# Kernel tuning notes

Hardware: AMD Instinct MI355X
Metric: run time of the kernel (lower is better)

## Reference

```python
import jax
import jax.numpy as jnp
from jax import lax

D_MODEL = 1024
BATCH = 8
SEQ = 2048
DEPTH = 2

CHUNK = 64
N_META = 16
D_CONV = 512
CONV_WIDTH = 31
N_HEADS = 8
Q_LORA = 256
KV_LORA = 128
NOPE_DIM = 64
ROPE_DIM = 32
QK_DIM = NOPE_DIM + ROPE_DIM
V_DIM = 64
ROPE_THETA = 10000.0
Q_BLOCK = 128
N_IN = 2 * D_CONV + Q_LORA + KV_LORA + ROPE_DIM + 2 * D_MODEL
PEER_HEADS = 8
PEER_QDIM = 256
PEER_HALF = PEER_QDIM // 2
N_KEYS = 128
N_EXPERTS = N_KEYS * N_KEYS
PEER_TOPK = 16
PEER_BLOCK = 256

EPS = 1e-6
MASK_VALUE = -1e30
PAD_CHUNK = 2 ** 30


def _rmsnorm(x, g):
    xf = x.astype(jnp.float32)
    y = xf * lax.rsqrt(jnp.mean(xf * xf, axis=-1, keepdims=True) + EPS)
    return (y * g.astype(jnp.float32)).astype(x.dtype)


def _layernorm(x, g, b):
    xf = x.astype(jnp.float32)
    mu = jnp.mean(xf, axis=-1, keepdims=True)
    xc = xf - mu
    y = xc * lax.rsqrt(jnp.mean(xc * xc, axis=-1, keepdims=True) + EPS)
    return (y * g.astype(jnp.float32) + b.astype(jnp.float32)).astype(x.dtype)


def _rope_tables(length):
    pos = jnp.arange(length, dtype=jnp.float32)
    inv = 1.0 / (ROPE_THETA ** (jnp.arange(0, ROPE_DIM, 2, dtype=jnp.float32) / ROPE_DIM))
    ang = pos[:, None] * inv[None, :]
    ang = jnp.concatenate([ang, ang], axis=-1)
    return jnp.cos(ang), jnp.sin(ang)


def _apply_rope(x, cos, sin):
    half = ROPE_DIM // 2
    x1, x2 = x[..., :half], x[..., half:]
    rot = jnp.concatenate([-x2, x1], axis=-1)
    c = cos[None, :, None, :].astype(x.dtype)
    s = sin[None, :, None, :].astype(x.dtype)
    return x * c + rot * s


def _chunk_ids(length):
    p = jnp.arange(length, dtype=jnp.int32)
    return jnp.where(p < N_META, 0, 1 + (p - N_META) // CHUNK).astype(jnp.int32)


def _chunk_causal_attention(q, k, v, chunk):
    B, L, H, dk = q.shape
    dv = v.shape[-1]
    l_pad = -(-L // Q_BLOCK) * Q_BLOCK
    pad = l_pad - L
    padw = ((0, 0), (0, pad), (0, 0), (0, 0))
    q = jnp.pad(q, padw)
    k = jnp.pad(k, padw).astype(jnp.float32)
    v = jnp.pad(v, padw)
    cid = jnp.pad(chunk, (0, pad), constant_values=PAD_CHUNK)
    scale = dk ** -0.5

    def block(i):
        qs = lax.dynamic_slice_in_dim(q, i * Q_BLOCK, Q_BLOCK, axis=1).astype(jnp.float32)
        qc = lax.dynamic_slice_in_dim(cid, i * Q_BLOCK, Q_BLOCK)
        s = jnp.einsum('bqhd,bkhd->bhqk', qs, k) * scale
        mask = cid[None, :] <= qc[:, None]
        s = jnp.where(mask[None, None], s, MASK_VALUE)
        p = jax.nn.softmax(s, axis=-1)
        return jnp.einsum('bhqk,bkhd->bqhd', p, v.astype(jnp.float32)).astype(v.dtype)

    out = lax.map(block, jnp.arange(l_pad // Q_BLOCK))
    out = jnp.transpose(out, (1, 0, 2, 3, 4)).reshape(B, l_pad, H, dv)
    return out[:, :L]


def _causal_depthwise_conv(x, w, b):
    C = x.shape[-1]
    xp = jnp.pad(x, ((0, 0), (CONV_WIDTH - 1, 0), (0, 0)))
    y = lax.conv_general_dilated(xp, w[:, None, :].astype(x.dtype), window_strides=(1,),
                                 padding='VALID', dimension_numbers=('NWC', 'WIO', 'NWC'),
                                 feature_group_count=C)
    return y + b.astype(x.dtype)


def _mixer_block(x, mix_g, w_in, conv_w, conv_b, conv_ln_g, conv_ln_b, w_conv_out,
                 q_a_g, w_uq, kv_a_g, w_ukv, q_norm_g, k_norm_g, w_mla_out, w_out,
                 cos, sin, chunk):
    B, L, _ = x.shape
    h = _rmsnorm(x, mix_g)
    z = h @ w_in
    o0 = 2 * D_CONV
    o1 = o0 + Q_LORA
    o2 = o1 + KV_LORA
    o3 = o2 + ROPE_DIM
    conv_in, c_q, c_kv, k_rope, gate_logits = (z[..., :o0], z[..., o0:o1], z[..., o1:o2],
                                              z[..., o2:o3], z[..., o3:])

    u = conv_in[..., :D_CONV] * jax.nn.sigmoid(conv_in[..., D_CONV:])
    u = _causal_depthwise_conv(u, conv_w, conv_b)
    u = jax.nn.silu(_layernorm(u, conv_ln_g, conv_ln_b))
    y_conv = u @ w_conv_out

    q = (_rmsnorm(c_q, q_a_g) @ w_uq).reshape(B, L, N_HEADS, QK_DIM)
    kv = (_rmsnorm(c_kv, kv_a_g) @ w_ukv).reshape(B, L, N_HEADS, NOPE_DIM + V_DIM)
    k_nope, v = kv[..., :NOPE_DIM], kv[..., NOPE_DIM:]
    k_r = jnp.broadcast_to(k_rope[:, :, None, :], (B, L, N_HEADS, ROPE_DIM))
    k = jnp.concatenate([k_nope, k_r], axis=-1)
    q = _rmsnorm(q, q_norm_g)
    k = _rmsnorm(k, k_norm_g)
    q = jnp.concatenate([q[..., :NOPE_DIM], _apply_rope(q[..., NOPE_DIM:], cos, sin)], axis=-1)
    k = jnp.concatenate([k[..., :NOPE_DIM], _apply_rope(k[..., NOPE_DIM:], cos, sin)], axis=-1)
    o = _chunk_causal_attention(q, k, v, chunk).reshape(B, L, N_HEADS * V_DIM)
    y_mla = o @ w_mla_out

    gates = jax.nn.sigmoid(gate_logits)
    merged = gates[..., :D_MODEL] * y_conv + gates[..., D_MODEL:] * y_mla
    return x + merged @ w_out


def _peer(h, wq, keys, u_table, v_table):
    B, L, D = h.shape
    T = B * L
    hf = h.reshape(T, D)
    q = (hf @ wq).reshape(T, PEER_HEADS, 2, PEER_HALF)
    s = jnp.einsum('thpd,hpnd->thpn', q, keys)
    sv, si = lax.top_k(s, PEER_TOPK)
    cand = (sv[:, :, 0, :, None] + sv[:, :, 1, None, :]).reshape(T, PEER_HEADS, PEER_TOPK * PEER_TOPK)
    cidx = (si[:, :, 0, :, None] * N_KEYS + si[:, :, 1, None, :]).reshape(T, PEER_HEADS, PEER_TOPK * PEER_TOPK)
    top_s, top_pos = lax.top_k(cand, PEER_TOPK)
    eidx = jnp.take_along_axis(cidx, top_pos, axis=-1)
    gw = jax.nn.softmax(top_s.astype(jnp.float32), axis=-1).astype(h.dtype)
    eidx = eidx.reshape(T, PEER_HEADS * PEER_TOPK)
    gw = gw.reshape(T, PEER_HEADS * PEER_TOPK)

    t_pad = -(-T // PEER_BLOCK) * PEER_BLOCK
    pad = t_pad - T
    nb = t_pad // PEER_BLOCK
    xs = jnp.pad(hf, ((0, pad), (0, 0))).reshape(nb, PEER_BLOCK, D)
    ids = jnp.pad(eidx, ((0, pad), (0, 0))).reshape(nb, PEER_BLOCK, PEER_HEADS * PEER_TOPK)
    ws = jnp.pad(gw, ((0, pad), (0, 0))).reshape(nb, PEER_BLOCK, PEER_HEADS * PEER_TOPK)

    def block(args):
        xb, ib, wb = args
        a = jnp.einsum('ted,td->te', u_table[ib], xb)
        act = jax.nn.gelu(a) * wb
        return jnp.einsum('te,ted->td', act, v_table[ib])

    out = lax.map(block, (xs, ids, ws)).reshape(t_pad, D)[:T]
    return out.reshape(B, L, D)


def setup_inputs(seed: int = 0) -> dict:
    key = jax.random.key(seed)
    ks = jax.random.split(key, 24)
    f32 = jnp.float32

    def w(k, shape, fan_in):
        return jax.random.normal(k, shape, f32) * (fan_in ** -0.5)

    def gain(k, shape):
        return 1.0 + 0.02 * jax.random.normal(k, shape, f32)

    def bias(k, shape):
        return 0.02 * jax.random.normal(k, shape, f32)

    return {
        'x': jax.random.normal(ks[0], (BATCH, SEQ, D_MODEL), f32),
        'meta_tokens': jax.random.normal(ks[1], (N_META, D_MODEL), f32),
        'mix_norm_g': gain(ks[2], (DEPTH, D_MODEL)),
        'w_in': w(ks[3], (DEPTH, D_MODEL, N_IN), D_MODEL),
        'conv_w': w(ks[4], (DEPTH, CONV_WIDTH, D_CONV), CONV_WIDTH),
        'conv_b': bias(ks[5], (DEPTH, D_CONV)),
        'conv_ln_g': gain(ks[6], (DEPTH, D_CONV)),
        'conv_ln_b': bias(ks[7], (DEPTH, D_CONV)),
        'w_conv_out': w(ks[8], (DEPTH, D_CONV, D_MODEL), D_CONV),
        'q_a_norm_g': gain(ks[9], (DEPTH, Q_LORA)),
        'w_uq': w(ks[10], (DEPTH, Q_LORA, N_HEADS * QK_DIM), Q_LORA),
        'kv_a_norm_g': gain(ks[11], (DEPTH, KV_LORA)),
        'w_ukv': w(ks[12], (DEPTH, KV_LORA, N_HEADS * (NOPE_DIM + V_DIM)), KV_LORA),
        'q_norm_g': gain(ks[13], (DEPTH, QK_DIM)),
        'k_norm_g': gain(ks[14], (DEPTH, QK_DIM)),
        'w_mla_out': w(ks[15], (DEPTH, N_HEADS * V_DIM, D_MODEL), N_HEADS * V_DIM),
        'w_out': w(ks[16], (DEPTH, D_MODEL, D_MODEL), D_MODEL),
        'ffn_norm_g': gain(ks[17], (DEPTH, D_MODEL)),
        'peer_wq': w(ks[18], (DEPTH, D_MODEL, PEER_HEADS * PEER_QDIM), D_MODEL),
        'peer_keys': w(ks[19], (DEPTH, PEER_HEADS, 2, N_KEYS, PEER_HALF), PEER_HALF),
        'peer_u': w(ks[20], (DEPTH, N_EXPERTS, D_MODEL), D_MODEL),
        'peer_v': w(ks[21], (DEPTH, N_EXPERTS, D_MODEL), D_MODEL),
    }


def reference(x, meta_tokens, mix_norm_g, w_in, conv_w, conv_b, conv_ln_g, conv_ln_b,
              w_conv_out, q_a_norm_g, w_uq, kv_a_norm_g, w_ukv, q_norm_g, k_norm_g,
              w_mla_out, w_out, ffn_norm_g, peer_wq, peer_keys, peer_u, peer_v):
    B = x.shape[0]
    meta = jnp.broadcast_to(meta_tokens[None].astype(x.dtype), (B, N_META, D_MODEL))
    h = jnp.concatenate([meta, x], axis=1)
    L = h.shape[1]
    cos, sin = _rope_tables(L)
    chunk = _chunk_ids(L)
    for l in range(DEPTH):
        h = _mixer_block(h, mix_norm_g[l], w_in[l], conv_w[l], conv_b[l], conv_ln_g[l],
                         conv_ln_b[l], w_conv_out[l], q_a_norm_g[l], w_uq[l], kv_a_norm_g[l],
                         w_ukv[l], q_norm_g[l], k_norm_g[l], w_mla_out[l], w_out[l],
                         cos, sin, chunk)
        h = h + _peer(_rmsnorm(h, ffn_norm_g[l]), peer_wq[l], peer_keys[l], peer_u[l], peer_v[l])
    return h[:, N_META:]
```

## Files before the change

kernel.hip:

```cpp
#include <hip/hip_runtime.h>
#include <cstdio>
#include <cstdint>

#ifndef MK_PER_PHASE
#define MK_PER_PHASE 0
#endif

typedef unsigned short bf16;
typedef short bf16x8 __attribute__((ext_vector_type(8)));
typedef float f32x4 __attribute__((ext_vector_type(4)));
typedef unsigned u32x4 __attribute__((ext_vector_type(4)));
typedef unsigned u32x2 __attribute__((ext_vector_type(2)));
typedef __bf16 bf16x2 __attribute__((ext_vector_type(2)));

constexpr int NB = 8, SEQ = 2048, NMETA = 16, L = SEQ + NMETA, T = NB * L, D = 1024;
constexpr int DC = 512, CW = 31, NH = 8, QL = 256, KVL = 128, NOPE = 64, ROPE = 32, QK = 96, VD = 64;
constexpr int NIN = 3488, NINP = 3584;
constexpr int NEXP = 16384;
constexpr float EPS = 1e-6f;
constexpr int MT = T / 128;
static_assert(T % 128 == 0, "T tiles");

constexpr size_t al256(size_t x) { return (x + 255) & ~(size_t)255; }
constexpr size_t WS_CTL = 0;
// ... 192 lines not shown
        __builtin_amdgcn_global_load_lds((const unsigned*)(A + (size_t)(8 * pc + rr) * lda + kt * 64 + cch * 8), (LAS unsigned*)(stage + pc * 1024), 16, 0, 0);
        __builtin_amdgcn_global_load_lds((const unsigned*)(Bt + (size_t)(8 * pc + rr) * ldb + kt * 64 + cch * 8), (LAS unsigned*)(stage + 16384 + pc * 1024), 16, 0, 0); }
}
__device__ __forceinline__ void gemm_core(f32x4 (&acc)[2][8], const bf16* A, int lda, const bf16* Bt, int ldb, int K, unsigned char* lds, int tid) {
    const int wave = __builtin_amdgcn_readfirstlane(tid >> 6), lane = tid & 63;
    const int nk = K >> 6;
    gemm_stage_glds(A, lda, Bt, ldb, 0, lds, wave, lane);
    asm volatile("s_waitcnt vmcnt(0)" ::: "memory");
    __syncthreads();
    for (int kt = 0; kt < nk; ++kt) {
        const int cur = kt & 1;
        if (kt + 1 < nk) gemm_stage_glds(A, lda, Bt, ldb, kt + 1, lds + (cur ^ 1) * 32768, wave, lane);
        gemm_compute_stage(acc, lds + cur * 32768, lds + cur * 32768 + 16384, wave, lane);
        asm volatile("s_waitcnt vmcnt(0)" ::: "memory");
        __syncthreads();
    }
}
__device__ __forceinline__ void acc_zero(f32x4 (&acc)[2][8]) {
#pragma unroll
    for (int mi = 0; mi < 2; ++mi)
#pragma unroll
        for (int ni = 0; ni < 8; ++ni) acc[mi][ni] = (f32x4){0.f, 0.f, 0.f, 0.f};
}
__device__ __forceinline__ float rstd_from_ssq8(const float* ssq, int tok) {
    const f32x4 a = *(const f32x4*)(ssq + (size_t)tok * 8), b = *(const f32x4*)(ssq + (size_t)tok * 8 + 4);
    const float s = ((a.x + a.y) + (a.z + a.w)) + ((b.x + b.y) + (b.z + b.w));
    return rsqrt_(s * (1.0f / 1024.0f) + EPS);
}

__device__ __forceinline__ int src_col(int mode, int np) {
    if (mode == 0) return np;
    if (mode == 2) { const int h = np >> 7, j = np & 127; return j < 96 ? h * 96 + j : -1; }
    if (np < 1024) { const int cblk = np >> 7, j = np & 127; return j < 64 ? 64 * cblk + j : 512 + 64 * cblk + (j - 64); }
    if (np < 1408) return np;
    if (np < 1536) { const int j = np - 1408; return j < 32 ? 1408 + j : -1; }
    return 1440 + (np - 1536);
}
__device__ __forceinline__ void p0_transpose_item(const float* W, int K, int N, bf16* Wt, int mode, const float* g, int item, float* scr, int lane) {
    const int nblk_k = K / 64, nb = item / nblk_k, kb = item % nblk_k, k0 = 64 * kb, n0 = 32 * nb;
    const int n = src_col(mode, n0 + (lane & 31));
    float wv[32], gv[32];
#pragma unroll
    for (int i = 0; i < 32; ++i) { const int kk = 2 * i + (lane >> 5); wv[i] = n >= 0 ? W[(size_t)(k0 + kk) * N + n] : 0.f; gv[i] = g ? g[k0 + kk] : 1.f; }
#pragma unroll
    for (int i = 0; i < 32; ++i) { const int kk = 2 * i + (lane >> 5); scr[kk * 33 + (lane & 31)] = wv[i] * gv[i]; }
    __builtin_amdgcn_s_waitcnt(0xC07F); asm volatile("" ::: "memory");
    const int cch = lane & 7;
#pragma unroll
    for (int j = 0; j < 4; ++j) { const int nl = (lane >> 3) + 8 * j; const float* s = scr + (8 * cch) * 33 + nl;
        u32x4 o; o.x = pk2(s[0 * 33], s[1 * 33]); o.y = pk2(s[2 * 33], s[3 * 33]); o.z = pk2(s[4 * 33], s[5 * 33]); o.w = pk2(s[6 * 33], s[7 * 33]);
        *(u32x4*)(Wt + (size_t)(n0 + nl) * K + k0 + 8 * cch) = o; }
    __builtin_amdgcn_s_waitcnt(0xC07F); asm volatile("" ::: "memory");
}
struct WDesc { int in_idx, K, N, Np, mode, g_idx; size_t off; };
__device__ __forceinline__ void phase_prologue(const Ctx& c0) {
    Ctx c = reopaque(c0);
    const int gw = c.vb * 4 + c.wave, NGW = c.G * 4;
    float* scr = (float*)(c.lds + c.wave * 8704);
    const WDesc wd[7] = {
        {3, 1024, NIN, NINP, 1, 2, 0}, {8, 512, 1024, 1024, 0, -1, OFF_WCO}, {10, 256, 768, 1024, 2, 9, OFF_WUQ}, {12, 128, 1024, 1024, 0, 11, OFF_WUKV},
        {15, 512, 1024, 1024, 0, -1, OFF_WMLA}, {16, 1024, 1024, 1024, 0, -1, OFF_WOUT}, {18, 1024, 2048, 2048, 0, 17, OFF_WPQ}};
    constexpr int ITEMS_PER_LAYER = (1024 / 64) * (NINP / 32) + (512 / 64) * 32 + (256 / 64) * 32 + (128 / 64) * 32 + (512 / 64) * 32 + (1024 / 64) * 32 + (1024 / 64) * 64;
    for (int it = gw; it < 2 * ITEMS_PER_LAYER; it += NGW) {
        const int l = it >= ITEMS_PER_LAYER ? 1 : 0; int r = it - l * ITEMS_PER_LAYER;
        const float* W = nullptr; const float* g = nullptr; bf16* Wt = nullptr; int K = 64, N = 32, mode = 0, rr = 0;
#pragma unroll
        for (int m = 0; m < 7; ++m) {
            const int items = (wd[m].K / 64) * (wd[m].Np / 32);
            if (r >= 0 && r < items) { K = wd[m].K; N = wd[m].N; mode = wd[m].mode; rr = r;
                W = c.in[wd[m].in_idx] + (size_t)l * wd[m].K * wd[m].N; g = wd[m].g_idx >= 0 ? c.in[wd[m].g_idx >= 0 ? wd[m].g_idx : 0] + (size_t)l * wd[m].K : nullptr;
                Wt = (bf16*)(c.ws + WS_WIN + l * SZ_WLAYER + wd[m].off); }
            r -= items;
        }
        p0_transpose_item(W, K, N, Wt, mode, g, rr, scr, c.lane);
    }
    const int gt = c.vb * NTHREADS + c.tid, NGT = c.G * NTHREADS;
    for (int l = 0; l < 2; ++l) {
        const float* src = c.in[19] + (size_t)l * 262144; bf16* dst = (bf16*)(c.ws + WS_WIN + l * SZ_WLAYER + OFF_KEYS);
        for (int i = gt; i < 262144 / 8; i += NGT) { const f32x4 a = *(const f32x4*)(src + i * 8), b = *(const f32x4*)(src + i * 8 + 4);
            u32x4 o; o.x = pk2(a.x, a.y); o.y = pk2(a.z, a.w); o.z = pk2(b.x, b.y); o.w = pk2(b.z, b.w); *(u32x4*)(dst + i * 8) = o; }
    }
    for (int l = 0; l < 2; ++l)
        for (int uv = 0; uv < 2; ++uv) {
            const float* src = c.in[20 + uv] + (size_t)l * NEXP * 1024; unsigned char* dst = c.ws + WS_TAB + (size_t)(l * 2 + uv) * SZ_TAB;
            f32x4 g4[4];
#pragma unroll
            for (int j = 0; j < 4; ++j) { const float sc = uv == 0 ? U_SCALE : TAB_SCALE; g4[j] = (f32x4){sc, sc, sc, sc}; if (uv == 0) g4[j] = g4[j] * *(const f32x4*)(c.in[17] + l * 1024 + 256 * j + 4 * c.lane); }
            for (int row = gw; row < NEXP; row += 2 * NGW) {
                const float* sp = src + (size_t)row * 1024 + 4 * c.lane; const int row2 = row + NGW; const bool two = row2 < NEXP;
                const float* sp2 = src + (size_t)(two ? row2 : row) * 1024 + 4 * c.lane;
                f32x4 a[4], b[4];
#pragma unroll
                for (int j = 0; j < 4; ++j) { a[j] = *(const f32x4*)(sp + 256 * j); b[j] = *(const f32x4*)(sp2 + 256 * j); }
#pragma unroll
                for (int j = 0; j < 4; ++j) { const f32x4 v = a[j] * g4[j];
                    if (uv == 0) *(unsigned short*)(dst + (size_t)row * 512 + 128 * j + 2 * c.lane) = (unsigned short)pack_i4x4(v);
                    else *(unsigned short*)(dst + (size_t)row * 512 + 128 * j + 2 * c.lane) = pack_fp4x4(v); }
                if (two) {
#pragma unroll
                    for (int j = 0; j < 4; ++j) { const f32x4 v = b[j] * g4[j];
                        if (uv == 0) *(unsigned short*)(dst + (size_t)row2 * 512 + 128 * j + 2 * c.lane) = (unsigned short)pack_i4x4(v);
                        else *(unsigned short*)(dst + (size_t)row2 * 512 + 128 * j + 2 * c.lane) = pack_fp4x4(v); } }
            }
        }
    { float* rope = WSP(float, WS_ROPE);
      for (int i = gt; i < L * 16; i += NGT) { const int pos = i >> 4, j = i & 15;
          const float inv = 1.0f / __builtin_exp2f((float)j * 0.8304820237218406f);
          const float angf = (float)pos * inv; const double ang = (double)angf;
          const double nq = __builtin_rint(ang * 0.63661977236758134308);
          double rr = __builtin_fma(-nq, 1.57079632679489655800e+00, ang); rr = __builtin_fma(-nq, 6.12323399573676603587e-17, rr);
          const double r2 = rr * rr;
          double sp = -1.0 / 1307674368000.0; sp = sp * r2 + 1.0 / 6227020800.0; sp = sp * r2 - 1.0 / 39916800.0; sp = sp * r2 + 1.0 / 362880.0; sp = sp * r2 - 1.0 / 5040.0; sp = sp * r2 + 1.0 / 120.0; sp = sp * r2 - 1.0 / 6.0; sp = sp * r2 * rr + rr;
          double cp = 1.0 / 87178291200.0; cp = cp * r2 - 1.0 / 479001600.0; cp = cp * r2 + 1.0 / 3628800.0; cp = cp * r2 - 1.0 / 40320.0; cp = cp * r2 + 1.0 / 720.0; cp = cp * r2 - 1.0 / 24.0; cp = cp * r2 + 0.5; cp = 1.0 - cp * r2;
          const int qd = ((int)nq) & 3;
          const double cv = qd == 0 ? cp : qd == 1 ? -sp : qd == 2 ? -cp : sp;
          const double sv_ = qd == 0 ? sp : qd == 1 ? cp : qd == 2 ? -sp : -cp;
          rope[2 * i] = (float)cv; rope[2 * i + 1] = (float)sv_; } }
    { bf16* hb = WSP(bf16, WS_HB); float* ssq = WSP(float, WS_SSQ);
      for (int t0_ = gw; t0_ < T; t0_ += 4 * NGW) {
          f32x4 v[4][4];
#pragma unroll
          for (int i = 0; i < 4; ++i) { const int t = t0_ + i * NGW < T ? t0_ + i * NGW : t0_; const int b = t / L, pos = t % L;
              const float* src = pos < NMETA ? c.in[1] + (size_t)pos * D : c.in[0] + ((size_t)b * SEQ + (pos - NMETA)) * D;
#pragma unroll
              for (int j = 0; j < 4; ++j) v[i][j] = *(const f32x4*)(src + j * 256 + c.lane * 4); }
#pragma unroll
          for (int i = 0; i < 4; ++i) { const int t = t0_ + i * NGW;
              if (t < T) { float s = 0.f;
#pragma unroll
                  for (int j = 0; j < 4; ++j) { const f32x4 x = v[i][j]; u32x2 o; o.x = pk2(x.x, x.y); o.y = pk2(x.z, x.w); *(u32x2*)(hb + (size_t)t * D + j * 256 + c.lane * 4) = o;
                      s += (x.x * x.x + x.y * x.y) + (x.z * x.z + x.w * x.w); }
                  s = wave_sum(s);
                  if (c.lane < 8) ssq[(size_t)t * 8 + c.lane] = c.lane == 0 ? s : 0.f; } }
      } }
}

__device__ __forceinline__ void phase_A(const Ctx& c0, int l) {
    Ctx c = reopaque(c0);
    const bf16* hb = WSP(bf16, WS_HB); const bf16* Wt = (const bf16*)(c.ws + WS_WIN + l * SZ_WLAYER);
    const float* ssq = WSP(float, WS_SSQ);
    bf16* uglu = WSP(bf16, WS_UGLU); bf16* cq = WSP(bf16, WS_CQ); bf16* ckv = WSP(bf16, WS_CKV); float* krope = WSP(float, WS_KROPE);
    float* ssqq = WSP(float, WS_SSQQ); float* ssqkv = WSP(float, WS_SSQKV); bf16* gates = WSP(bf16, WS_GATES);
    constexpr int NT = NINP / 128;
    const int r = c.lane & 15, q = c.lane >> 4;
    const int xcd = c.vb / (c.G / 8), lb = c.vb % (c.G / 8), xm = xcd & 1, xn = xcd >> 1;
    const int m_lo = xm ? (MT + 1) / 2 : 0, m_cnt = xm ? MT / 2 : (MT + 1) / 2;
    for (int j = lb; j < m_cnt * 7; j += c.G / 8) {
        const int mt = m_lo + j / 7, nt = xn * 7 + j % 7;
        f32x4 acc[2][8]; acc_zero(acc);
        gemm_core(acc, hb + (size_t)mt * 128 * D, D, Wt + (size_t)nt * 128 * D, D, D, c.lds, c.tid);
#pragma unroll
        for (int mi = 0; mi < 2; ++mi) {
            const int tok = mt * 128 + 32 * c.wave + 16 * mi + r;
            const float rs = rstd_from_ssq8(ssq, tok);
            if (nt < 8) {
#pragma unroll
                for (int ni = 0; ni < 4; ++ni) { const f32x4 v = acc[mi][ni] * rs, g = acc[mi][ni + 4] * rs;
                    u32x2 o; o.x = pk2(v.x * sigmoidf_(g.x), v.y * sigmoidf_(g.y)); o.y = pk2(v.z * sigmoidf_(g.z), v.w * sigmoidf_(g.w));
                    *(u32x2*)(uglu + (size_t)tok * DC + nt * 64 + 16 * ni + 4 * q) = o; }
            } else if (nt < 11) {
                bf16* dst = nt < 10 ? cq + (size_t)tok * QL + (nt - 8) * 128 : ckv + (size_t)tok * KVL;
                float ss = 0.f;
#pragma unroll
                for (int ni = 0; ni < 8; ++ni) { const f32x4 v = acc[mi][ni] * rs; ss += (v.x * v.x + v.y * v.y) + (v.z * v.z + v.w * v.w);
                    u32x2 o; o.x = pk2(v.x, v.y); o.y = pk2(v.z, v.w); *(u32x2*)(dst + 16 * ni + 4 * q) = o; }
                ss = quad_sum(ss);
                if (q == 0) { if (nt < 10) ssqq[(size_t)tok * 2 + (nt - 8)] = ss; else ssqkv[tok] = ss; }
            } else if (nt == 11) {
#pragma unroll
                for (int ni = 0; ni < 2; ++ni) *(f32x4*)(krope + (size_t)tok * 32 + 16 * ni + 4 * q) = acc[mi][ni] * rs;
            } else {
#pragma unroll
                for (int ni = 0; ni < 8; ++ni) { const f32x4 v = acc[mi][ni] * rs;
                    u32x2 o; o.x = pk2(sigmoidf_(v.x), sigmoidf_(v.y)); o.y = pk2(sigmoidf_(v.z), sigmoidf_(v.w));
                    *(u32x2*)(gates + (size_t)tok * 2048 + (nt - 12) * 128 + 16 * ni + 4 * q) = o; }
            }
        }
    }
}

__device__ __forceinline__ void phaseB_q_item(Ctx& c, int l, int mt, int head) {
    const bf16* cq = WSP(bf16, WS_CQ); const bf16* Wt = (const bf16*)(c.ws + WS_WIN + l * SZ_WLAYER + OFF_WUQ);
    const float* ssqq = WSP(float, WS_SSQQ); const float* rope = WSP(float, WS_ROPE); const float* qg = c.in[13] + l * QK; bf16* Qb = WSP(bf16, WS_Q);
    const int r = c.lane & 15, q = c.lane >> 4;
    f32x4 acc[2][8]; acc_zero(acc);
// ... 496 lines not shown
        for (int k = 0; k < 16; ++k) { s[k] = fast_exp2((s[k] - mx) * 1.4426950409f); sum += s[k]; }
        const float inv = 1.0f / sum;
        typedef unsigned long long u64;
        u64 hlo = 0ull, hhi = 0ull;
#pragma unroll
        for (int k = 0; k < 16; ++k) { const int sl = e[k] >> 10; if (sl < 8) hlo += 1ull << (8 * sl); else hhi += 1ull << (8 * (sl - 8)); }
        u64 ilo = hlo, ihi = hhi;
#pragma unroll
        for (int d = 1; d < 8; d <<= 1) { const u64 a_ = __shfl_up(ilo, d, 8), b_ = __shfl_up(ihi, d, 8); if ((tid & 7) >= d) { ilo += a_; ihi += b_; } }
        const u64 tlo = __shfl(ilo, 7, 8), thi = __shfl(ihi, 7, 8);
        const u64 ones = 0x0101010101010101ull;
        const u64 inlo = tlo * ones, inhi = thi * ones + (inlo >> 56) * ones;
        const u64 stlo = inlo - tlo, sthi = inhi - thi;
        u64 rlo = stlo + (ilo - hlo), rhi = sthi + (ihi - hhi);
        const int tokn = th >> 3;
#pragma unroll
        for (int k = 0; k < 16; ++k) { const int sl = e[k] >> 10; int pos;
            if (sl < 8) { pos = (int)((rlo >> (8 * sl)) & 255ull); rlo += 1ull << (8 * sl); } else { pos = (int)((rhi >> (8 * (sl - 8))) & 255ull); rhi += 1ull << (8 * (sl - 8)); }
            eidx[(size_t)tokn * 128 + pos] = e[k]; gw[(size_t)tokn * 128 + pos] = s[k] * inv; }
        if ((tid & 7) == 0) { u64* sp = (u64*)(stb + (size_t)tokn * 16); sp[0] = stlo; sp[1] = sthi; }
        __builtin_amdgcn_s_waitcnt(0xC07F); asm volatile("" ::: "memory");
    }
}

typedef float f32x2 __attribute__((ext_vector_type(2)));
constexpr int G2_WSTRIDE = 14336, G2_MAXTOK = 9;
__device__ __forceinline__ float fp8dot4(unsigned w, unsigned x01, unsigned x23, float acc) {
    const bf16x2 lo = __builtin_amdgcn_cvt_scalef32_pk_bf16_fp8(w, 1.0f, false), hi = __builtin_amdgcn_cvt_scalef32_pk_bf16_fp8(w, 1.0f, true);
    acc = __builtin_amdgcn_fdot2_f32_bf16(lo, __builtin_bit_cast(bf16x2, x01), acc, false);
    return __builtin_amdgcn_fdot2_f32_bf16(hi, __builtin_bit_cast(bf16x2, x23), acc, false);
}
__device__ __forceinline__ float reduce8_transposed(const float (&p)[8], int lane) {
    float s[4];
#pragma unroll
    for (int k = 0; k < 4; ++k) { auto r = __builtin_amdgcn_permlane32_swap(__float_as_uint(p[k]), __float_as_uint(p[k + 4]), false, false); s[k] = __uint_as_float(r[0]) + __uint_as_float(r[1]); }
    float t[2];
#pragma unroll
    for (int k = 0; k < 2; ++k) { auto r = __builtin_amdgcn_permlane16_swap(__float_as_uint(s[k]), __float_as_uint(s[k + 2]), false, false); t[k] = __uint_as_float(r[0]) + __uint_as_float(r[1]); }
    const float u0 = t[0] + dpp<0x128>(t[0]), u1 = t[1] + dpp<0x128>(t[1]);
    float r = (lane & 8) ? u1 : u0;
    r += dpp<0xB1>(r); r += dpp<0x4E>(r); r += dpp<0x141>(r);
    return r;
}
typedef int i32x4 __attribute__((ext_vector_type(4)));
typedef _Float16 h2 __attribute__((ext_vector_type(2)));
__device__ __forceinline__ void fp4fma8(h2 (&acc)[8], int o, unsigned w, h2 a2) {
    acc[o] = __builtin_elementwise_fma(a2, __builtin_bit_cast(h2, __builtin_amdgcn_cvt_scalef32_pk_f16_fp4(w, 1.0f, 0)), acc[o]);
    acc[o + 1] = __builtin_elementwise_fma(a2, __builtin_bit_cast(h2, __builtin_amdgcn_cvt_scalef32_pk_f16_fp4(w, 1.0f, 1)), acc[o + 1]);
    acc[o + 2] = __builtin_elementwise_fma(a2, __builtin_bit_cast(h2, __builtin_amdgcn_cvt_scalef32_pk_f16_fp4(w, 1.0f, 2)), acc[o + 2]);
    acc[o + 3] = __builtin_elementwise_fma(a2, __builtin_bit_cast(h2, __builtin_amdgcn_cvt_scalef32_pk_f16_fp4(w, 1.0f, 3)), acc[o + 3]);
}
__device__ __forceinline__ void g2_u_chunk(u32x2 (&u)[8], const unsigned char* U, const int* pe_next, const float* pw_c, float* act_c, const u32x2 xq, float rs, int lane) {
    const i32x4 e0 = *(const i32x4*)pe_next, e1 = *(const i32x4*)(pe_next + 4);
    const int en[8] = {e0.x, e0.y, e0.z, e0.w, e1.x, e1.y, e1.z, e1.w};
    float p[8];
#pragma unroll
    for (int k = 0; k < 8; k += 2) {
        int d0 = __builtin_amdgcn_sdot8((int)u[k].x, (int)xq.x, 0, false), d1 = __builtin_amdgcn_sdot8((int)u[k + 1].x, (int)xq.x, 0, false);
        d0 = __builtin_amdgcn_sdot8((int)u[k].y, (int)xq.y, d0, false); d1 = __builtin_amdgcn_sdot8((int)u[k + 1].y, (int)xq.y, d1, false);
        p[k] = (float)d0; p[k + 1] = (float)d1;
        asm volatile("" : "+v"(p[k]), "+v"(p[k + 1]));
        u[k] = *(const u32x2*)(U + (size_t)__builtin_amdgcn_readfirstlane(en[k]) * 512 + lane * 8);
        u[k + 1] = *(const u32x2*)(U + (size_t)__builtin_amdgcn_readfirstlane(en[k + 1]) * 512 + lane * 8);
    }
    const float a = reduce8_transposed(p, lane);
    const int row = (lane >> 3) & 7;
    if ((lane & 7) == 0) { const _Float16 hv = (_Float16)(gelu_tanh(a * rs) * pw_c[row]); act_c[row] = __builtin_bit_cast(float, (h2){hv, hv}); }
}
__device__ __forceinline__ void g2_v_chunk(u32x2 (&v)[8], const unsigned char* V, const int* pe_next, const float* act_c, h2 (&acc)[8], int lane) {
    const i32x4 e0 = *(const i32x4*)pe_next, e1 = *(const i32x4*)(pe_next + 4);
    const int en[8] = {e0.x, e0.y, e0.z, e0.w, e1.x, e1.y, e1.z, e1.w};
    const f32x4 a0 = *(const f32x4*)act_c, a1 = *(const f32x4*)(act_c + 4);
    const float av[8] = {a0.x, a0.y, a0.z, a0.w, a1.x, a1.y, a1.z, a1.w};
#pragma unroll
    for (int k = 0; k < 8; k += 2) {
        const h2 a2 = __builtin_bit_cast(h2, av[k]), b2 = __builtin_bit_cast(h2, av[k + 1]);
        fp4fma8(acc, 0, v[k].x, a2); fp4fma8(acc, 4, v[k].y, a2);
        fp4fma8(acc, 0, v[k + 1].x, b2); fp4fma8(acc, 4, v[k + 1].y, b2);
        asm volatile("" : "+v"(acc[0]), "+v"(acc[1]), "+v"(acc[2]), "+v"(acc[3]), "+v"(acc[4]), "+v"(acc[5]), "+v"(acc[6]), "+v"(acc[7]));
        v[k] = *(const u32x2*)(V + (size_t)__builtin_amdgcn_readfirstlane(en[k]) * 512 + lane * 8);
        v[k + 1] = *(const u32x2*)(V + (size_t)__builtin_amdgcn_readfirstlane(en[k + 1]) * 512 + lane * 8);
    }
}
__device__ __forceinline__ void g2_finish_token(Ctx& c, int l, int tok, const f32x2 (&acc)[8], int lane) {
    float* h = WSP(float, WS_H); bf16* hbw = WSP(bf16, WS_HB); float* ssqw = WSP(float, WS_SSQ);
    float* hp = h + (size_t)tok * D + lane * 16;
    f32x4 r0 = *(const f32x4*)hp, r1 = *(const f32x4*)(hp + 4), r2 = *(const f32x4*)(hp + 8), r3 = *(const f32x4*)(hp + 12);
    r0 += (f32x4){acc[0].x, acc[0].y, acc[1].x, acc[1].y}; r1 += (f32x4){acc[2].x, acc[2].y, acc[3].x, acc[3].y};
    r2 += (f32x4){acc[4].x, acc[4].y, acc[5].x, acc[5].y}; r3 += (f32x4){acc[6].x, acc[6].y, acc[7].x, acc[7].y};
    if (l == 0) {
        *(f32x4*)hp = r0; *(f32x4*)(hp + 4) = r1; *(f32x4*)(hp + 8) = r2; *(f32x4*)(hp + 12) = r3;
        u32x4 o0, o1; o0.x = pk2(r0.x, r0.y); o0.y = pk2(r0.z, r0.w); o0.z = pk2(r1.x, r1.y); o0.w = pk2(r1.z, r1.w);
        o1.x = pk2(r2.x, r2.y); o1.y = pk2(r2.z, r2.w); o1.z = pk2(r3.x, r3.y); o1.w = pk2(r3.z, r3.w);
        *(u32x4*)(hbw + (size_t)tok * D + lane * 16) = o0; *(u32x4*)(hbw + (size_t)tok * D + lane * 16 + 8) = o1;
        float ss = (r0.x * r0.x + r0.y * r0.y) + (r0.z * r0.z + r0.w * r0.w) + (r1.x * r1.x + r1.y * r1.y) + (r1.z * r1.z + r1.w * r1.w)
                 + (r2.x * r2.x + r2.y * r2.y) + (r2.z * r2.z + r2.w * r2.w) + (r3.x * r3.x + r3.y * r3.y) + (r3.z * r3.z + r3.w * r3.w);
        ss = wave_sum_dpp(ss);
        if (lane < 8) ssqw[(size_t)tok * 8 + lane] = lane == 0 ? ss : 0.f;
    } else {
        const int b = tok / L, pos = tok - b * L;
        if (pos >= NMETA) { float* op = c.out + ((size_t)b * SEQ + (pos - NMETA)) * D + lane * 16;
            *(f32x4*)op = r0; *(f32x4*)(op + 4) = r1; *(f32x4*)(op + 8) = r2; *(f32x4*)(op + 12) = r3; }
    }
}
__device__ __forceinline__ void phase_G2(const Ctx& c0, int l) {
    Ctx c = reopaque(c0);
    const bf16* hb = WSP(bf16, WS_HB); const float* ssq = WSP(float, WS_SSQ); const int* pe = WSP(int, WS_EIDX); const float* pw = WSP(float, WS_GW);
    const unsigned char* U = c.ws + WS_TAB + (size_t)(l * 2) * SZ_TAB; const unsigned char* V = c.ws + WS_TAB + (size_t)(l * 2 + 1) * SZ_TAB;
    const int lane = c.lane, wave = c.wave;
    const int gw = c.vb * 4 + wave, t0 = l == 1 ? gw * 8 + NMETA * ((gw >> 8) + 1) : gw * 8;
    const bool has_x = l == 0 && (c.vb & 3) == 0; const int tx = T - 128 + (c.vb >> 2);
    unsigned char* wl = c.lds + wave * G2_WSTRIDE;
    int* pe_l = (int*)wl; float* pw_l = (float*)(wl + 4608); float* act_l = (float*)(wl + 9216);
#pragma unroll
    for (int j = 0; j < G2_MAXTOK; ++j) { const int tok = j < 8 ? t0 + j : (has_x ? tx : t0);
        pe_l[j * 128 + lane] = pe[(size_t)tok * 128 + lane]; pe_l[j * 128 + 64 + lane] = pe[(size_t)tok * 128 + 64 + lane];
        pw_l[j * 128 + lane] = pw[(size_t)tok * 128 + lane]; pw_l[j * 128 + 64 + lane] = pw[(size_t)tok * 128 + 64 + lane]; }
    const int xlo = has_x ? 4 * wave : 16, xhi = has_x ? 4 * wave + 4 : 16;
    {
        u32x2 xq[G2_MAXTOK]; float rs[G2_MAXTOK];
#pragma unroll
        for (int j = 0; j < G2_MAXTOK; ++j) { const int tok = j < 8 ? t0 + j : (has_x ? tx : t0);
            const u32x4 lo = *(const u32x4*)(hb + (size_t)tok * D + lane * 16), hi = *(const u32x4*)(hb + (size_t)tok * D + lane * 16 + 8);
            const float sx = rstd_from_ssq8(ssq, tok) * X_SCALE;
            const f32x4 f0 = (f32x4){bf_lo(lo.x), bf_hi(lo.x), bf_lo(lo.y), bf_hi(lo.y)} * sx, f1 = (f32x4){bf_lo(lo.z), bf_hi(lo.z), bf_lo(lo.w), bf_hi(lo.w)} * sx;
            const f32x4 f2 = (f32x4){bf_lo(hi.x), bf_hi(hi.x), bf_lo(hi.y), bf_hi(hi.y)} * sx, f3 = (f32x4){bf_lo(hi.z), bf_hi(hi.z), bf_lo(hi.w), bf_hi(hi.w)} * sx;
            xq[j].x = pack_i4x4(f0) | (pack_i4x4(f1) << 16); xq[j].y = pack_i4x4(f2) | (pack_i4x4(f3) << 16);
            rs[j] = 1.0f / (X_SCALE * U_SCALE); }
        u32x2 u[8];
#pragma unroll
        for (int k = 0; k < 8; ++k) u[k] = *(const u32x2*)(U + (size_t)__builtin_amdgcn_readfirstlane(pe_l[k]) * 512 + lane * 8);
#pragma unroll 1
        for (int ch = 0; ch < 16; ++ch) {
            const int cn = ch < 15 ? ch + 1 : 0;
            const bool x_here = ch >= xlo && ch < xhi;
#pragma unroll
            for (int j = 0; j < 8; ++j) {
                const int* pe_next = j < 7 ? pe_l + (j + 1) * 128 + ch * 8 : (x_here ? pe_l + 8 * 128 + ch * 8 : pe_l + cn * 8);
                g2_u_chunk(u, U, pe_next, pw_l + j * 128 + ch * 8, act_l + j * 128 + ch * 8, xq[j], rs[j], lane); }
            if (x_here) g2_u_chunk(u, U, pe_l + cn * 8, pw_l + 8 * 128 + ch * 8, act_l + 8 * 128 + ch * 8, xq[8], rs[8], lane);
        }
    }
    h2 acc[G2_MAXTOK][8];
#pragma unroll
    for (int j = 0; j < G2_MAXTOK; ++j)
#pragma unroll
        for (int i = 0; i < 8; ++i) acc[j][i] = (h2){(_Float16)0.f, (_Float16)0.f};
    {
        u32x2 v[8];
#pragma unroll
        for (int k = 0; k < 8; ++k) v[k] = *(const u32x2*)(V + (size_t)__builtin_amdgcn_readfirstlane(pe_l[k]) * 512 + lane * 8);
#pragma unroll 1
        for (int ch = 0; ch < 16; ++ch) {
            const int cn = ch < 15 ? ch + 1 : 0;
            const bool x_here = ch >= xlo && ch < xhi;
#pragma unroll
            for (int j = 0; j < 8; ++j) {
                const int* pe_next = j < 7 ? pe_l + (j + 1) * 128 + ch * 8 : (x_here ? pe_l + 8 * 128 + ch * 8 : pe_l + cn * 8);
                g2_v_chunk(v, V, pe_next, act_l + j * 128 + ch * 8, acc[j], lane); }
            if (x_here) g2_v_chunk(v, V, pe_l + cn * 8, act_l + 8 * 128 + ch * 8, acc[8], lane);
        }
    }
#pragma unroll
    for (int j = 0; j < 8; ++j) { f32x2 af[8];
#pragma unroll
        for (int i = 0; i < 8; ++i) af[i] = (f32x2){(float)acc[j][i].x, (float)acc[j][i].y} * TAB_INV;
        g2_finish_token(c, l, t0 + j, af, lane); }
    f32x2 accx[8];
#pragma unroll
    for (int i = 0; i < 8; ++i) accx[i] = (f32x2){(float)acc[8][i].x, (float)acc[8][i].y} * TAB_INV;
    __syncthreads();
    if (has_x) {
        f32x2* part = (f32x2*)(c.lds + wave * G2_WSTRIDE);
#pragma unroll
        for (int i = 0; i < 8; ++i) part[i * 64 + lane] = accx[i];
    }
    __syncthreads();
    if (has_x && wave == 0) {
        f32x2 tot[8];
#pragma unroll
        for (int i = 0; i < 8; ++i) { tot[i] = accx[i];
#pragma unroll
            for (int w = 1; w < 4; ++w) tot[i] += ((const f32x2*)(c.lds + w * G2_WSTRIDE))[i * 64 + lane]; }
        g2_finish_token(c, l, tx, tot, lane);
    }
    __syncthreads();
}

struct Args { const float* in[22]; float* out; unsigned char* ws; int ph_lo, ph_hi; };
constexpr int N_PHASES = 17;

__global__ void __launch_bounds__(NTHREADS, 2) fwd_kernel(Args args) {
    extern __shared__ __attribute__((aligned(16))) unsigned char lds_raw[];
    Ctx c;
#pragma unroll
    for (int i = 0; i < 22; ++i) c.in[i] = args.in[i];
    c.out = args.out; c.ws = args.ws; c.lds = lds_raw;
    c.tid = threadIdx.x; c.lane = c.tid & 63; c.wave = __builtin_amdgcn_readfirstlane(c.tid >> 6);
    c.G = gridDim.x; { const int bx = blockIdx.x; c.vb = (c.G % 8 == 0) ? (bx % 8) * (c.G / 8) + bx / 8 : bx; }
    volatile unsigned* misc = (volatile unsigned*)(c.lds + LDS_MISC);
    if (c.tid < 16) misc[c.tid] = 0u;
    __syncthreads();
    const int lo = args.ph_lo, hi = args.ph_hi;
    const bool multi = (hi - lo) > 1;
    XcdBarrier bar; bar.bar = WSP(unsigned, WS_CTL) + CW_BAR; bar.x = 0; bar.st = misc;
    if (multi) bar = xcd_barrier_post(WSP(unsigned, WS_CTL) + CW_BAR, misc);
#define IN_(k) (lo <= (k) && (k) < hi)
#define SEAM_(k) do { if ((k) + 1 < hi) xcd_barrier(bar); } while (0)
    if (IN_(0)) { phase_prologue(c); SEAM_(0); }
#pragma unroll 1
    for (int l = 0; l < 2; ++l) {
        const int p0 = 1 + 8 * l;
        if (IN_(p0 + 0)) { phase_A(c, l); SEAM_(p0 + 0); }
        if (IN_(p0 + 1)) { phase_B(c, l); SEAM_(p0 + 1); }
        if (IN_(p0 + 2)) { phase_C(c, l); SEAM_(p0 + 2); }
        if (IN_(p0 + 3)) { phase_D(c, l); SEAM_(p0 + 3); }
        if (IN_(p0 + 4)) { phase_E(c, l); SEAM_(p0 + 4); }
        if (IN_(p0 + 5)) { phase_F(c, l); SEAM_(p0 + 5); }
        if (IN_(p0 + 6)) { phase_F3(c, l); if (p0 + 7 < hi) { asm volatile("s_waitcnt vmcnt(0)" ::: "memory"); __syncthreads(); } }
        if (IN_(p0 + 7)) { phase_G2(c, l); SEAM_(p0 + 7); }
    }
}

extern "C" void kernel_launch(void* const* d_in, const int* in_sizes, int n_in, void* d_out, int out_size, void* d_ws, size_t ws_size, hipStream_t stream) {
    static int grid = 0;
    if (grid == 0) {
        if (n_in != 22 || out_size != NB * SEQ * D || ws_size < WS_END) { fprintf(stderr, "kernel_launch: unexpected shapes (n_in %d out %d ws %zu need %zu)\n", n_in, out_size, ws_size, (size_t)WS_END); grid = -1; return; }
        int dev = 0, cus = 0, per_cu = 0;
        hipGetDevice(&dev); hipDeviceGetAttribute(&cus, hipDeviceAttributeMultiprocessorCount, dev);
        if (hipFuncSetAttribute((const void*)fwd_kernel, hipFuncAttributeMaxDynamicSharedMemorySize, LDS_BYTES) != hipSuccess) { fprintf(stderr, "kernel_launch: hipFuncSetAttribute failed\n"); grid = -1; return; }
        if (hipOccupancyMaxActiveBlocksPerMultiprocessor(&per_cu, (const void*)fwd_kernel, NTHREADS, LDS_BYTES) != hipSuccess || per_cu < 1) { fprintf(stderr, "kernel_launch: occupancy query failed (%d)\n", per_cu); per_cu = 1; (void)hipGetLastError(); }
        if (per_cu > 2) per_cu = 2;
        grid = cus * per_cu;
        if (grid != 512) { fprintf(stderr, "kernel_launch: grid %d unsupported by phase G2 (needs 512 workgroups)\n", grid); grid = -1; return; }
        fprintf(stderr, "kernel_launch: grid %d (%d per CU), lds %d, ws need %zu have %zu\n", grid, per_cu, LDS_BYTES, (size_t)WS_END, ws_size);
    }
    if (grid < 0) return;
    hipMemsetAsync((char*)d_ws + WS_CTL, 0, CTL_BYTES, stream);
    Args a{};
    for (int i = 0; i < 22; ++i) a.in[i] = (const float*)d_in[i];
    a.out = (float*)d_out; a.ws = (unsigned char*)d_ws;
#if MK_PER_PHASE
    for (int ph = 0; ph < N_PHASES; ++ph) { a.ph_lo = ph; a.ph_hi = ph + 1; hipLaunchKernelGGL(fwd_kernel, dim3(grid), dim3(NTHREADS), LDS_BYTES, stream, a); }
#else
// ... 7 lines not shown
```

Before: 1.808 ms.

## Interleave PEER U and V expert tables and fuse their gather passes

Stores the quantized U (int4) and V (fp4) expert rows interleaved in one 1024-byte record, so a single 16-byte load per lane fetches both the down and up weights for an expert. The G2 phase now computes the activation and accumulates the V contribution in one pass, instead of running a separate U pass that stages activations in LDS and then a V pass. The aim is to halve the number of random gathers and the loop overhead, and to drop the activation round-trip through LDS. In exchange it holds two tokens' prefetch buffers in registers, which raises register pressure. The extra-token path now issues its loads without prefetch overlap.

New measurement: 1.780 ms. About the same (-1.5%).

```diff
diff --git a/kernel.hip b/kernel.hip
--- a/kernel.hip
+++ b/kernel.hip
@@ -298,7 +298,7 @@
     }
     for (int l = 0; l < 2; ++l)
         for (int uv = 0; uv < 2; ++uv) {
-            const float* src = c.in[20 + uv] + (size_t)l * NEXP * 1024; unsigned char* dst = c.ws + WS_TAB + (size_t)(l * 2 + uv) * SZ_TAB;
+            const float* src = c.in[20 + uv] + (size_t)l * NEXP * 1024; unsigned char* dst = c.ws + WS_TAB + (size_t)(l * 2) * SZ_TAB + 8 * uv;
             f32x4 g4[4];
 #pragma unroll
             for (int j = 0; j < 4; ++j) { const float sc = uv == 0 ? U_SCALE : TAB_SCALE; g4[j] = (f32x4){sc, sc, sc, sc}; if (uv == 0) g4[j] = g4[j] * *(const f32x4*)(c.in[17] + l * 1024 + 256 * j + 4 * c.lane); }
@@ -310,13 +310,13 @@
                 for (int j = 0; j < 4; ++j) { a[j] = *(const f32x4*)(sp + 256 * j); b[j] = *(const f32x4*)(sp2 + 256 * j); }
 #pragma unroll
                 for (int j = 0; j < 4; ++j) { const f32x4 v = a[j] * g4[j];
-                    if (uv == 0) *(unsigned short*)(dst + (size_t)row * 512 + 128 * j + 2 * c.lane) = (unsigned short)pack_i4x4(v);
-                    else *(unsigned short*)(dst + (size_t)row * 512 + 128 * j + 2 * c.lane) = pack_fp4x4(v); }
+                    if (uv == 0) *(unsigned short*)(dst + (size_t)row * 1024 + 256 * j + 16 * (c.lane >> 2) + 2 * (c.lane & 3)) = (unsigned short)pack_i4x4(v);
+                    else *(unsigned short*)(dst + (size_t)row * 1024 + 256 * j + 16 * (c.lane >> 2) + 2 * (c.lane & 3)) = pack_fp4x4(v); }
                 if (two) {
 #pragma unroll
                     for (int j = 0; j < 4; ++j) { const f32x4 v = b[j] * g4[j];
-                        if (uv == 0) *(unsigned short*)(dst + (size_t)row2 * 512 + 128 * j + 2 * c.lane) = (unsigned short)pack_i4x4(v);
-                        else *(unsigned short*)(dst + (size_t)row2 * 512 + 128 * j + 2 * c.lane) = pack_fp4x4(v); } }
+                        if (uv == 0) *(unsigned short*)(dst + (size_t)row2 * 1024 + 256 * j + 16 * (c.lane >> 2) + 2 * (c.lane & 3)) = (unsigned short)pack_i4x4(v);
+                        else *(unsigned short*)(dst + (size_t)row2 * 1024 + 256 * j + 16 * (c.lane >> 2) + 2 * (c.lane & 3)) = pack_fp4x4(v); } }
             }
         }
     { float* rope = WSP(float, WS_ROPE);
@@ -979,6 +979,26 @@
         v[k + 1] = *(const u32x2*)(V + (size_t)__builtin_amdgcn_readfirstlane(en[k + 1]) * 512 + lane * 8);
     }
 }
+template <bool REFILL>
+__device__ __forceinline__ void g2_uv_chunk(u32x4 (&w)[8], const unsigned char* TB, const int* pe_next, const float* pw_c, const u32x2 xq, float rs, h2 (&acc)[8], int lane) {
+    const i32x4 e0 = *(const i32x4*)pe_next, e1 = *(const i32x4*)(pe_next + 4);
+    const int en[8] = {e0.x, e0.y, e0.z, e0.w, e1.x, e1.y, e1.z, e1.w};
+    float p[8];
+#pragma unroll
+    for (int k = 0; k < 8; ++k) { int d = __builtin_amdgcn_sdot8((int)w[k].x, (int)xq.x, 0, false); d = __builtin_amdgcn_sdot8((int)w[k].y, (int)xq.y, d, false); p[k] = (float)d; }
+    const float a = reduce8_transposed(p, lane);
+    const _Float16 hv = (_Float16)(gelu_tanh(a * rs) * pw_c[(lane >> 3) & 7]);
+    const int apk = (int)__builtin_bit_cast(unsigned, (h2){hv, hv});
+#pragma unroll
+    for (int k = 0; k < 8; k += 2) {
+        const h2 a2 = __builtin_bit_cast(h2, __builtin_amdgcn_readlane(apk, 8 * k)), b2 = __builtin_bit_cast(h2, __builtin_amdgcn_readlane(apk, 8 * k + 8));
+        fp4fma8(acc, 0, w[k].z, a2); fp4fma8(acc, 4, w[k].w, a2);
+        fp4fma8(acc, 0, w[k + 1].z, b2); fp4fma8(acc, 4, w[k + 1].w, b2);
+        asm volatile("" : "+v"(acc[0]), "+v"(acc[1]), "+v"(acc[2]), "+v"(acc[3]), "+v"(acc[4]), "+v"(acc[5]), "+v"(acc[6]), "+v"(acc[7]));
+        if (REFILL) { w[k] = *(const u32x4*)(TB + (size_t)__builtin_amdgcn_readfirstlane(en[k]) * 1024 + lane * 16);
+            w[k + 1] = *(const u32x4*)(TB + (size_t)__builtin_amdgcn_readfirstlane(en[k + 1]) * 1024 + lane * 16); }
+    }
+}
 __device__ __forceinline__ void g2_finish_token(Ctx& c, int l, int tok, const f32x2 (&acc)[8], int lane) {
     float* h = WSP(float, WS_H); bf16* hbw = WSP(bf16, WS_HB); float* ssqw = WSP(float, WS_SSQ);
     float* hp = h + (size_t)tok * D + lane * 16;
@@ -1003,7 +1023,7 @@
 __device__ __forceinline__ void phase_G2(const Ctx& c0, int l) {
     Ctx c = reopaque(c0);
     const bf16* hb = WSP(bf16, WS_HB); const float* ssq = WSP(float, WS_SSQ); const int* pe = WSP(int, WS_EIDX); const float* pw = WSP(float, WS_GW);
-    const unsigned char* U = c.ws + WS_TAB + (size_t)(l * 2) * SZ_TAB; const unsigned char* V = c.ws + WS_TAB + (size_t)(l * 2 + 1) * SZ_TAB;
+    const unsigned char* TB = c.ws + WS_TAB + (size_t)(l * 2) * SZ_TAB;
     const int lane = c.lane, wave = c.wave;
     const int gw = c.vb * 4 + wave, t0 = l == 1 ? gw * 8 + NMETA * ((gw >> 8) + 1) : gw * 8;
     const bool has_x = l == 0 && (c.vb & 3) == 0; const int tx = T - 128 + (c.vb >> 2);
@@ -1014,6 +1034,7 @@
         pe_l[j * 128 + lane] = pe[(size_t)tok * 128 + lane]; pe_l[j * 128 + 64 + lane] = pe[(size_t)tok * 128 + 64 + lane];
         pw_l[j * 128 + lane] = pw[(size_t)tok * 128 + lane]; pw_l[j * 128 + 64 + lane] = pw[(size_t)tok * 128 + 64 + lane]; }
     const int xlo = has_x ? 4 * wave : 16, xhi = has_x ? 4 * wave + 4 : 16;
+    h2 acc[G2_MAXTOK][8];
     {
         u32x2 xq[G2_MAXTOK]; float rs[G2_MAXTOK];
 #pragma unroll
@@ -1024,39 +1045,32 @@
             const f32x4 f2 = (f32x4){bf_lo(hi.x), bf_hi(hi.x), bf_lo(hi.y), bf_hi(hi.y)} * sx, f3 = (f32x4){bf_lo(hi.z), bf_hi(hi.z), bf_lo(hi.w), bf_hi(hi.w)} * sx;
             xq[j].x = pack_i4x4(f0) | (pack_i4x4(f1) << 16); xq[j].y = pack_i4x4(f2) | (pack_i4x4(f3) << 16);
             rs[j] = 1.0f / (X_SCALE * U_SCALE); }
-        u32x2 u[8];
-#pragma unroll
-        for (int k = 0; k < 8; ++k) u[k] = *(const u32x2*)(U + (size_t)__builtin_amdgcn_readfirstlane(pe_l[k]) * 512 + lane * 8);
+        h2 acc_[G2_MAXTOK][8];
+#pragma unroll
+        for (int j = 0; j < G2_MAXTOK; ++j)
+#pragma unroll
+            for (int i = 0; i < 8; ++i) acc_[j][i] = (h2){(_Float16)0.f, (_Float16)0.f};
+        u32x4 w[2][8];
+#pragma unroll
+        for (int k = 0; k < 8; ++k) { w[0][k] = *(const u32x4*)(TB + (size_t)__builtin_amdgcn_readfirstlane(pe_l[k]) * 1024 + lane * 16);
+            w[1][k] = *(const u32x4*)(TB + (size_t)__builtin_amdgcn_readfirstlane(pe_l[128 + k]) * 1024 + lane * 16); }
 #pragma unroll 1
         for (int ch = 0; ch < 16; ++ch) {
             const int cn = ch < 15 ? ch + 1 : 0;
-            const bool x_here = ch >= xlo && ch < xhi;
 #pragma unroll
             for (int j = 0; j < 8; ++j) {
-                const int* pe_next = j < 7 ? pe_l + (j + 1) * 128 + ch * 8 : (x_here ? pe_l + 8 * 128 + ch * 8 : pe_l + cn * 8);
-                g2_u_chunk(u, U, pe_next, pw_l + j * 128 + ch * 8, act_l + j * 128 + ch * 8, xq[j], rs[j], lane); }
-            if (x_here) g2_u_chunk(u, U, pe_l + cn * 8, pw_l + 8 * 128 + ch * 8, act_l + 8 * 128 + ch * 8, xq[8], rs[8], lane);
+                const int* pe_next = j < 6 ? pe_l + (j + 2) * 128 + ch * 8 : pe_l + (j - 6) * 128 + cn * 8;
+                g2_uv_chunk<true>(w[j & 1], TB, pe_next, pw_l + j * 128 + ch * 8, xq[j], rs[j], acc_[j], lane); }
+            if (ch >= xlo && ch < xhi) {
+                u32x4 wx[8];
+#pragma unroll
+                for (int k = 0; k < 8; ++k) wx[k] = *(const u32x4*)(TB + (size_t)__builtin_amdgcn_readfirstlane(pe_l[8 * 128 + ch * 8 + k]) * 1024 + lane * 16);
+                g2_uv_chunk<false>(wx, TB, pe_l, pw_l + 8 * 128 + ch * 8, xq[8], rs[8], acc_[8], lane); }
         }
-    }
-    h2 acc[G2_MAXTOK][8];
-#pragma unroll
-    for (int j = 0; j < G2_MAXTOK; ++j)
-#pragma unroll
-        for (int i = 0; i < 8; ++i) acc[j][i] = (h2){(_Float16)0.f, (_Float16)0.f};
-    {
-        u32x2 v[8];
-#pragma unroll
-        for (int k = 0; k < 8; ++k) v[k] = *(const u32x2*)(V + (size_t)__builtin_amdgcn_readfirstlane(pe_l[k]) * 512 + lane * 8);
-#pragma unroll 1
-        for (int ch = 0; ch < 16; ++ch) {
-            const int cn = ch < 15 ? ch + 1 : 0;
-            const bool x_here = ch >= xlo && ch < xhi;
-#pragma unroll
-            for (int j = 0; j < 8; ++j) {
-                const int* pe_next = j < 7 ? pe_l + (j + 1) * 128 + ch * 8 : (x_here ? pe_l + 8 * 128 + ch * 8 : pe_l + cn * 8);
-                g2_v_chunk(v, V, pe_next, act_l + j * 128 + ch * 8, acc[j], lane); }
-            if (x_here) g2_v_chunk(v, V, pe_l + cn * 8, act_l + 8 * 128 + ch * 8, acc[8], lane);
-        }
+#pragma unroll
+        for (int j = 0; j < G2_MAXTOK; ++j)
+#pragma unroll
+            for (int i = 0; i < 8; ++i) acc[j][i] = acc_[j][i];
     }
 #pragma unroll
     for (int j = 0; j < 8; ++j) { f32x2 af[8];
```
